# Kernel tuning notes

Hardware: AMD Instinct MI355X
Metric: run time of the kernel (lower is better)

The kernel has to match this reference:

```python
import math
import jax, jax.numpy as jnp
from jax import lax
import numpy as np

D_MODEL = 1024
BATCH = 32
SEQ = 256
DEPTH = 1
DEC_BATCH = 8
DEC_SEQ = 1024
PAST_LEN = 256

GRID_W = 64
A_WIDTH = D_MODEL // 2
B_WIDTH = D_MODEL - A_WIDTH
H_A = 4
DV_A = A_WIDTH // H_A
DK_A = DV_A // 2
H_B = 4
DV_B = B_WIDTH // H_B
DK_B = DV_B // 2
GATE_RANK = 16
GATE_NORM = 16.0
GLA_CHUNK = 64
D_FF = 4 * D_MODEL
N_MOD = 6
Q_BLOCK = 128
ROPE_BASE = 10000.0
EPS = 1e-6


def rmsnorm(x, g):
    xf = x.astype(jnp.float32)
    y = xf * lax.rsqrt(jnp.mean(xf * xf, axis=-1, keepdims=True) + EPS)
    return (y * g.astype(jnp.float32)).astype(x.dtype)


def rope_1d(x, pos):
    half = x.shape[-1] // 2
    inv = ROPE_BASE ** (-jnp.arange(half, dtype=jnp.float32) / half)
    ang = pos.astype(jnp.float32)[:, None] * inv[None, :]
    cos, sin = jnp.cos(ang).astype(x.dtype), jnp.sin(ang).astype(x.dtype)
    x1, x2 = x[..., :half], x[..., half:]
    return jnp.concatenate([x1 * cos - x2 * sin, x1 * sin + x2 * cos], axis=-1)


def rope2d(x, row_pos, col_pos):
    d = x.shape[-1] // 2
    return jnp.concatenate([rope_1d(x[..., :d], row_pos), rope_1d(x[..., d:], col_pos)], axis=-1)


def diff_attention(q1, q2, k1, k2, v, lam):
    B, H, Lq, d = q1.shape
    nb = Lq // Q_BLOCK
    scale = d ** -0.5

    def to_blocks(q):
        return jnp.moveaxis(q.reshape(B, H, nb, Q_BLOCK, d), 2, 0)

    def one_block(qs):
        a1, a2 = qs
        s1 = jnp.einsum('bhqd,bhkd->bhqk', a1, k1).astype(jnp.float32) * scale
        s2 = jnp.einsum('bhqd,bhkd->bhqk', a2, k2).astype(jnp.float32) * scale
        p = jax.nn.softmax(s1, axis=-1) - lam * jax.nn.softmax(s2, axis=-1)
        return jnp.einsum('bhqk,bhkv->bhqv', p.astype(v.dtype), v)

    o = lax.map(one_block, (to_blocks(q1), to_blocks(q2)))
    return jnp.moveaxis(o, 0, 2).reshape(B, H, Lq, v.shape[-1])


def gla_scan(q, k, v, g, s0):
    B, H, L, dk = q.shape
    dv = v.shape[-1]
    n = L // GLA_CHUNK

    def chunks(t):
        return jnp.moveaxis(t.astype(jnp.float32).reshape(B, H, n, GLA_CHUNK, t.shape[-1]), 2, 0)

    causal = jnp.tril(jnp.ones((GLA_CHUNK, GLA_CHUNK), dtype=bool))[:, :, None]

    def step(S, inp):
        qc, kc, vc, gc = inp
        b = jnp.cumsum(gc, axis=-2)
        o_inter = jnp.einsum('bhtk,bhkv->bhtv', qc * jnp.exp(b), S)
        diff = b[..., :, None, :] - b[..., None, :, :]
        decay = jnp.where(causal, jnp.exp(jnp.where(causal, diff, 0.0)), 0.0)
        att = jnp.einsum('bhtk,bhsk,bhtsk->bhts', qc, kc, decay)
        o = o_inter + jnp.einsum('bhts,bhsv->bhtv', att, vc)
        b_last = b[..., -1:, :]
        S_new = jnp.exp(b_last)[..., 0, :, None] * S + jnp.einsum('bhsk,bhsv->bhkv', kc * jnp.exp(b_last - b), vc)
        return S_new, o

    S_fin, o = lax.scan(step, s0.astype(jnp.float32), (chunks(q), chunks(k), chunks(v), chunks(g)))
    return jnp.moveaxis(o, 0, 2).reshape(B, H, L, dv), S_fin


def adaln(cvec, lw):
    m = jax.nn.silu(cvec) @ lw['w_ada'] + lw['b_ada']
    return [t[:, None, :] for t in jnp.split(m, N_MOD, axis=-1)]


def token_mixers(h, lw, lam_init, pos, ctx_k, ctx_v, s0_f, s0_b):
    B, L, _ = h.shape
    sizes = [H_A * 2 * DK_A, H_A * 2 * DK_A, H_A * DV_A, H_B * DK_B, H_B * DK_B,
             H_B * DV_B, H_B * DV_B, GATE_RANK, GATE_RANK]
    cuts = [int(s) for s in np.cumsum(sizes)[:-1]]
    qa, ka, va, qb, kb, vb, rb, glf, glb = jnp.split(h @ lw['w_in'], cuts, axis=-1)

    def heads(t, nh):
        return t.reshape(B, L, nh, -1).transpose(0, 2, 1, 3)

    qa, ka, va = heads(qa, H_A), heads(ka, H_A), heads(va, H_A)
    q1, q2, k1, k2 = qa[..., :DK_A], qa[..., DK_A:], ka[..., :DK_A], ka[..., DK_A:]
    if pos is not None:
        row_pos, col_pos = pos
        q1, q2, k1, k2 = (rope2d(t, row_pos, col_pos) for t in (q1, q2, k1, k2))
    own_k = jnp.concatenate([k1, k2], axis=-1)
    if ctx_k is not None:
        keys = jnp.concatenate([ctx_k, own_k], axis=2)
        values = jnp.concatenate([ctx_v, va], axis=2)
    else:
        keys, values = own_k, va
    f32 = jnp.float32
    lam = (jnp.exp(jnp.sum(lw['lam_q1'].astype(f32) * lw['lam_k1'].astype(f32)))
           - jnp.exp(jnp.sum(lw['lam_q2'].astype(f32) * lw['lam_k2'].astype(f32))) + lam_init)
    o_a = diff_attention(q1, q2, keys[..., :DK_A], keys[..., DK_A:], values, lam)
    o_a = rmsnorm(o_a, lw['diff_norm']) * (1.0 - lam_init)
    o_a = o_a.transpose(0, 2, 1, 3).reshape(B, L, H_A * DV_A)

    qb = heads(qb, H_B) * (DK_B ** -0.5)
    kb, vb = heads(kb, H_B), heads(vb, H_B)
    g_f = heads(jax.nn.log_sigmoid((glf @ lw['w_gate_fwd'] + lw['b_gate_fwd']).astype(f32)) / GATE_NORM, H_B)
    g_b = heads(jax.nn.log_sigmoid((glb @ lw['w_gate_bwd'] + lw['b_gate_bwd']).astype(f32)) / GATE_NORM, H_B)
    if s0_f is None:
        s0_f = jnp.zeros((B, H_B, DK_B, DV_B), f32)
        s0_b = jnp.zeros((B, H_B, DK_B, DV_B), f32)
    o_f, s_f = gla_scan(qb, kb, vb, g_f, s0_f)
    flip = lambda t: jnp.flip(t, axis=2)
    o_b, s_b = gla_scan(flip(qb), flip(kb), flip(vb), flip(g_b), s0_b)
    o_g = rmsnorm(o_f + flip(o_b), lw['gla_norm'])
    o_g = (o_g.transpose(0, 2, 1, 3).reshape(B, L, H_B * DV_B) * jax.nn.silu(rb.astype(f32))).astype(h.dtype)

    out = jnp.concatenate([o_a, o_g], axis=-1) @ lw['w_out']
    return out, (own_k, va, s_f, s_b)


def layer(x, cvec, lw, lam_init, pos, ctx_k, ctx_v, s0_f, s0_b):
    shift1, scale1, gate1, shift2, scale2, gate2 = adaln(cvec, lw)
    h = rmsnorm(x, lw['norm_attn_pre']) * (1.0 + scale1) + shift1
    mix, ctx_tensors = token_mixers(h, lw, lam_init, pos, ctx_k, ctx_v, s0_f, s0_b)
    x = x + gate1 * rmsnorm(mix, lw['norm_attn_post'])
    h2 = rmsnorm(x, lw['norm_mlp_pre']) * (1.0 + scale2) + shift2
    f = jnp.square(jax.nn.relu(h2 @ lw['w_mlp1'])) @ lw['w_mlp2']
    x = x + gate2 * rmsnorm(f, lw['norm_mlp_post'])
    return x, ctx_tensors


def setup_inputs(seed: int = 0) -> dict:
    key = jax.random.key(seed)
    ks = jax.random.split(key, 32)
    nrm = lambda k, shape, s=1.0: jax.random.normal(k, shape, jnp.float32) * s
    gain = lambda k: 1.0 + nrm(k, (DEPTH, D_MODEL), 0.05)
    in_cols = 2 * H_A * 2 * DK_A + H_A * DV_A + 2 * H_B * DK_B + 2 * H_B * DV_B + 2 * GATE_RANK
    return {
        "x_prompt": nrm(ks[0], (BATCH, SEQ, D_MODEL)),
        "x_sample": nrm(ks[1], (DEC_BATCH, DEC_SEQ, D_MODEL)),
        "c": nrm(ks[2], (DEC_BATCH, D_MODEL)),
        "cache_k": nrm(ks[3], (DEC_BATCH, DEPTH, H_A, PAST_LEN, 2 * DK_A)),
        "cache_v": nrm(ks[4], (DEC_BATCH, DEPTH, H_A, PAST_LEN, DV_A)),
        "state_fwd": nrm(ks[5], (DEC_BATCH, DEPTH, H_B, DK_B, DV_B), 0.5),
        "state_bwd": nrm(ks[6], (DEC_BATCH, DEPTH, H_B, DK_B, DV_B), 0.5),
        "c_ctx": nrm(ks[7], (D_MODEL,)),
        "w_ada": nrm(ks[8], (DEPTH, D_MODEL, N_MOD * D_MODEL), 0.5 * D_MODEL ** -0.5),
        "b_ada": nrm(ks[9], (DEPTH, N_MOD * D_MODEL), 0.02),
        "norm_attn_pre": gain(ks[10]),
        "norm_attn_post": gain(ks[11]),
        "norm_mlp_pre": gain(ks[12]),
        "norm_mlp_post": gain(ks[13]),
        "w_in": nrm(ks[14], (DEPTH, D_MODEL, in_cols), D_MODEL ** -0.5),
        "w_gate_fwd": nrm(ks[15], (DEPTH, GATE_RANK, H_B * DK_B), GATE_RANK ** -0.5),
        "b_gate_fwd": nrm(ks[16], (DEPTH, H_B * DK_B), 0.1),
        "w_gate_bwd": nrm(ks[17], (DEPTH, GATE_RANK, H_B * DK_B), GATE_RANK ** -0.5),
        "b_gate_bwd": nrm(ks[18], (DEPTH, H_B * DK_B), 0.1),
        "lam_q1": nrm(ks[19], (DEPTH, DK_A), 0.1),
        "lam_k1": nrm(ks[20], (DEPTH, DK_A), 0.1),
        "lam_q2": nrm(ks[21], (DEPTH, DK_A), 0.1),
        "lam_k2": nrm(ks[22], (DEPTH, DK_A), 0.1),
        "diff_norm": 1.0 + nrm(ks[23], (DEPTH, DV_A), 0.05),
        "gla_norm": 1.0 + nrm(ks[24], (DEPTH, DV_B), 0.05),
        "w_out": nrm(ks[25], (DEPTH, D_MODEL, D_MODEL), D_MODEL ** -0.5),
        "w_mlp1": nrm(ks[26], (DEPTH, D_MODEL, D_FF), D_MODEL ** -0.5),
        "w_mlp2": nrm(ks[27], (DEPTH, D_FF, D_MODEL), D_FF ** -0.5),
    }


def reference(x_prompt, x_sample, c, cache_k, cache_v, state_fwd, state_bwd, c_ctx,
              w_ada, b_ada, norm_attn_pre, norm_attn_post, norm_mlp_pre, norm_mlp_post,
              w_in, w_gate_fwd, b_gate_fwd, w_gate_bwd, b_gate_bwd,
              lam_q1, lam_k1, lam_q2, lam_k2, diff_norm, gla_norm, w_out, w_mlp1, w_mlp2):
    n_lat = x_sample.shape[1]
    ROWS = n_lat // GRID_W
    row_pos = jnp.repeat(jnp.arange(ROWS, dtype=jnp.int32), GRID_W)
    col_pos = jnp.arange(ROWS * GRID_W, dtype=jnp.int32) % GRID_W
    pos = (row_pos, col_pos)

    y_prompt, y_sample = x_prompt, x_sample
    new_k, new_v, new_sf, new_sb = [], [], [], []
    for l in range(DEPTH):
        lw = {
            'w_ada': w_ada[l], 'b_ada': b_ada[l],
            'norm_attn_pre': norm_attn_pre[l], 'norm_attn_post': norm_attn_post[l],
            'norm_mlp_pre': norm_mlp_pre[l], 'norm_mlp_post': norm_mlp_post[l],
            'w_in': w_in[l], 'w_gate_fwd': w_gate_fwd[l], 'b_gate_fwd': b_gate_fwd[l],
            'w_gate_bwd': w_gate_bwd[l], 'b_gate_bwd': b_gate_bwd[l],
            'lam_q1': lam_q1[l], 'lam_k1': lam_k1[l], 'lam_q2': lam_q2[l], 'lam_k2': lam_k2[l],
            'diff_norm': diff_norm[l], 'gla_norm': gla_norm[l], 'w_out': w_out[l],
            'w_mlp1': w_mlp1[l], 'w_mlp2': w_mlp2[l],
        }
        lam_init = 0.8 - 0.6 * math.exp(-0.3 * l)
        y_prompt, (k_c, v_c, s_f, s_b) = layer(y_prompt, c_ctx[None, :], lw, lam_init,
                                                None, None, None, None, None)
        new_k.append(k_c)
        new_v.append(v_c)
        new_sf.append(s_f)
        new_sb.append(s_b)
        y_sample, _ = layer(y_sample, c, lw, lam_init, pos,
                            cache_k[:, l], cache_v[:, l], state_fwd[:, l], state_bwd[:, l])
    new_cache_k = jnp.stack(new_k, axis=1)
    new_cache_v = jnp.stack(new_v, axis=1)
    new_state_fwd = jnp.stack(new_sf, axis=1)
    new_state_bwd = jnp.stack(new_sb, axis=1)
    return (y_prompt, y_sample, new_cache_k, new_cache_v, new_state_fwd, new_state_bwd)
```

## Files before the change

kernel.hip:

```cpp
#include <hip/hip_runtime.h>
#include <hip/hip_cooperative_groups.h>
#include <cstdio>
#include <cstdint>
#include <cmath>
namespace cg = cooperative_groups;
namespace pg8 {
#define PG8_LAS __attribute__((address_space(3)))
typedef unsigned short bf16_t;
typedef short bf16x8 __attribute__((ext_vector_type(8)));
typedef float f32x4 __attribute__((ext_vector_type(4)));
typedef unsigned u32x4 __attribute__((ext_vector_type(4)));
constexpr int BM = 256, BK = 64, HALF = 128, HTB = HALF * BK * 2  , STAGE_BYTES = 8 * HTB, NXCD = 8, WGM = 8;

__host__ __device__ __forceinline__ int lds_byte(int r, int c) { const int st = (r >> 4) * 2 + (c >> 5), rr = r & 15, cc = c & 31, ob = rr * 64 + cc * 2; return st * 1024 + (ob ^ (((ob >> 9) & 1) << 5)); }
__host__ __device__ __forceinline__ void stage_rc(int b, int& R, int& C) { const int st = b / 1024, sb = b % 1024, swz = sb ^ (((sb >> 9) & 1) << 5); R = (st >> 1) * 16 + swz / 64; C = (st & 1) * 32 + (swz % 64) / 2; }
__host__ __device__ __forceinline__ int perm32(int rho) { const int n = rho >> 4, i = rho & 15; return 8 * (i >> 2) + 4 * n + (i & 3); }

struct Unit { int pm, pn; };
struct Gemm { const bf16_t* A; const bf16_t* Bt; int M, N, K; };

struct StaticOrder {
    int nM, nN, nwg, G, c;
    __host__ __device__ void init(int M, int N, int G_, int c_) { nM = M / BM; nN = N / BM; nwg = nM * nN; G = G_; c = c_; }
    __host__ __device__ bool next(int i, Unit& u) const {
// ... 141 lines not shown
#define REP_GLA 1
#endif
#ifndef REP_P5
#define REP_P5 1
#endif
#ifndef REP_P7
#define REP_P7 1
#endif
#ifndef REP_P8
#define REP_P8 1
#endif
#ifndef USE_CG_SYNC
#define USE_CG_SYNC 0
#endif
#ifndef MK_N_LAUNCHES
#define MK_N_LAUNCHES 1
#endif
#define LAS __attribute__((address_space(3)))
typedef unsigned short bf16;
typedef unsigned v4u __attribute__((ext_vector_type(4)));
typedef unsigned v2u __attribute__((ext_vector_type(2)));
typedef float f32x4 __attribute__((ext_vector_type(4)));
typedef short bf16x8 __attribute__((ext_vector_type(8)));
typedef short s16x4 __attribute__((ext_vector_type(4)));

constexpr int D = 1024, M = 16384, MP = 8192, NPROJ = 3104, NPP = 3328, FF = 4096;
constexpr int C_QA = 0, C_KA = 512, C_VA = 1024, C_QB = 1536, C_KB = 1792, C_VB = 2048, C_RB = 2560, C_GL = 3072;
constexpr float EPS = 1e-6f;
constexpr int NWAVES = 8, NTHR = 512;
constexpr int LDS_BYTES = 147456;

constexpr size_t MiB = 1u << 20;
constexpr size_t WS_WIN = 2 * MiB, WS_WOUT = 9 * MiB, WS_W1 = 11 * MiB, WS_W2 = 19 * MiB;
constexpr size_t WS_MOD = 27 * MiB, WS_ROPE = 27 * MiB + 512 * 1024, WS_CK = 28 * MiB, WS_CV = 30 * MiB;
constexpr size_t WS_XN = 32 * MiB, WS_PROJ = 64 * MiB, WS_GATE = 168 * MiB, WS_A2 = 170 * MiB, WS_OGF = 202 * MiB, WS_OGB = 218 * MiB;
constexpr size_t WS_MIX = 64 * MiB, WS_H = 64 * MiB, WS_F = 192 * MiB;
constexpr size_t O_Y = 0, O_NK = 16777216, O_NV = 20971520, O_SF = 25165824, O_SB = 26214400;

struct Params {
    const float *xp, *xs, *c, *cache_k, *cache_v, *state_f, *state_b, *c_ctx, *w_ada, *b_ada;
    const float *g_attn_pre, *g_attn_post, *g_mlp_pre, *g_mlp_post, *w_in, *wg_f, *bg_f, *wg_b, *bg_b;
    const float *lq1, *lk1, *lq2, *lk2, *diff_norm, *gla_norm, *w_out, *w_mlp1, *w_mlp2;
    float* out; unsigned char* ws;
    int ph_lo, ph_hi;
};

__device__ __forceinline__ unsigned f2bf(float f) { unsigned u = __builtin_bit_cast(unsigned, f); return (u + 0x7fffu + ((u >> 16) & 1u)) >> 16; }
__device__ __forceinline__ unsigned pk2(float lo, float hi) { return f2bf(lo) | (f2bf(hi) << 16); }
__device__ __forceinline__ float bf2f(unsigned short b) { return __builtin_bit_cast(float, (unsigned)b << 16); }
__device__ __forceinline__ float bflo(unsigned w) { return __builtin_bit_cast(float, w << 16); }
__device__ __forceinline__ float bfhi(unsigned w) { return __builtin_bit_cast(float, w & 0xffff0000u); }
__device__ __forceinline__ float wave_sum(float v) {
#pragma unroll
    for (int o = 1; o < 64; o <<= 1) v += __shfl_xor(v, o);
    return v;
}
__device__ __forceinline__ s16x4 trrd(const LAS unsigned char* p) { return __builtin_bit_cast(s16x4, __builtin_amdgcn_ds_read_tr16_b64_v4i16((LAS s16x4*)p)); }
__device__ __forceinline__ bf16x8 cat4(s16x4 lo, s16x4 hi) { return (bf16x8){lo[0], lo[1], lo[2], lo[3], hi[0], hi[1], hi[2], hi[3]}; }
__device__ __forceinline__ bf16x8 pack8(f32x4 a, f32x4 b) { v4u w; w.x = pk2(a[0], a[1]); w.y = pk2(a[2], a[3]); w.z = pk2(b[0], b[1]); w.w = pk2(b[2], b[3]); return __builtin_bit_cast(bf16x8, w); }
#define MFMA16(a, b, c) __builtin_amdgcn_mfma_f32_16x16x32_bf16((a), (b), (c), 0, 0, 0)

namespace pg8 {
struct EpiF32 {
    static constexpr bool PERM = true, AFTER_DRAIN = false;
    float* O; int ldc;
    __device__ __forceinline__ void operator()(const f32x4 (&acc)[2][2][4][2], const Unit& u, int wr, int wc, int fr, int fq) const {
#pragma unroll
// ... 221 lines not shown
            f32x4 z = (f32x4){0.f, 0.f, 0.f, 0.f};
            S1[kb] = MFMA16(k0, Qf[0], z); S1[kb] = MFMA16(k1, Qf[1], S1[kb]);
            S2[kb] = MFMA16(k2, Qf[2], z); S2[kb] = MFMA16(k3, Qf[3], S2[kb]);
        }
        softmax_step(S1, m1, l1, O1);
        softmax_step(S2, m2, l2, O2);
        bf16x8 P1[2], P2[2];
#pragma unroll
        for (int kk = 0; kk < 2; ++kk) { P1[kk] = pack8(S1[2 * kk], S1[2 * kk + 1]); P2[kk] = pack8(S2[2 * kk], S2[2 * kk + 1]); }
        const LAS unsigned char* vb = Vb + (4 * g + (fr >> 2)) * VP + 8 * (fr & 3);
#pragma unroll
        for (int kk = 0; kk < 2; ++kk)
#pragma unroll
            for (int c = 0; c < 8; ++c) {
                const s16x4 lo = trrd(vb + kk * 32 * VP + c * 32), hi = trrd(vb + kk * 32 * VP + 16 * VP + c * 32);
                const bf16x8 vf = cat4(lo, hi);
                O1[c] = MFMA16(vf, P1[kk], O1[c]); O2[c] = MFMA16(vf, P2[kk], O2[c]);
            }
        if (t + 1 < NT) att_store(lds + ((t + 1) & 1) * ABUF, tid, kr, vr);
        __syncthreads();
    }
    l1 += __shfl_xor(l1, 16); l1 += __shfl_xor(l1, 32); l2 += __shfl_xor(l2, 16); l2 += __shfl_xor(l2, 32);
    const float i1 = 1.0f / l1, i2 = lam / l2; float ss = 0.f;
#pragma unroll
    for (int c = 0; c < 8; ++c) { O1[c] = O1[c] * i1 - O2[c] * i2; ss += (O1[c][0] * O1[c][0] + O1[c][1] * O1[c][1]) + (O1[c][2] * O1[c][2] + O1[c][3] * O1[c][3]); }
    ss += __shfl_xor(ss, 16); ss += __shfl_xor(ss, 32);
    const float rstd = (1.0f / sqrtf(ss * (1.f / 128.f) + EPS)) * 0.8f;
    bf16* A2 = (bf16*)(p.ws + WS_A2) + (size_t)qrow * D + h * 128 + 4 * g;
#pragma unroll
    for (int c = 0; c < 8; ++c) { const f32x4 dn = *(const f32x4*)(p.diff_norm + 16 * c + 4 * g); const f32x4 o = O1[c] * rstd * dn;
        v2u w; w.x = pk2(o[0], o[1]); w.y = pk2(o[2], o[3]); *(v2u*)(A2 + 16 * c) = w; }
}

constexpr int QP = 144, HP = 160;
constexpr int G_QT = 0, G_KT = 64 * QP, G_KH = 2 * 64 * QP, G_VT = G_KH + 64 * HP, G_BL = G_VT + 64 * HP, G_WG = G_BL + 256, G_BG = G_WG + 4096, G_END = G_BG + 256;
__device__ __forceinline__ float logsig(float x) { return fminf(x, 0.f) - __logf(1.f + __expf(-fabsf(x))); }

__device__ __forceinline__ void gla_unit(const Params& p, LAS unsigned char* lds, int samp, int b, int h, int dir, int dvh) {
    const int tid = threadIdx.x, lane = tid & 63, wave = __builtin_amdgcn_readfirstlane(tid >> 6), g = lane >> 4, fr = lane & 15;
    const bf16* PROJ = (const bf16*)(p.ws + WS_PROJ); const float* GATE = (const float*)(p.ws + WS_GATE);
    bf16* OG = (bf16*)(p.ws + (dir ? WS_OGB : WS_OGF));
    const int L = samp ? 1024 : 256, NC = L / 64, rowbase = samp ? MP + b * 1024 : b * 256;
    const int c = wave & 3, ah = wave >> 2;
    LAS float* WgL = (LAS float*)(lds + G_WG); LAS float* BgL = (LAS float*)(lds + G_BG); LAS float* BL = (LAS float*)(lds + G_BL);
    {
        const float* wg = dir ? p.wg_b : p.wg_f; const float* bg = dir ? p.bg_b : p.bg_f;
        for (int i = tid; i < 1024; i += NTHR) WgL[i] = wg[(i >> 6) * 256 + h * 64 + (i & 63)];
        if (tid < 64) BgL[tid] = bg[h * 64 + tid];
    }
    f32x4 S[4];
    if (samp) { const float* st = (dir ? p.state_b : p.state_f) + (size_t)(b * 4 + h) * 64 * 128 + dvh * 64 + 16 * c + fr;
#pragma unroll
        for (int kb = 0; kb < 4; ++kb)
#pragma unroll
            for (int r = 0; r < 4; ++r) S[kb][r] = st[(16 * kb + 4 * g + r) * 128]; }
    else {
#pragma unroll
        for (int kb = 0; kb < 4; ++kb) S[kb] = (f32x4){0.f, 0.f, 0.f, 0.f}; }
    __syncthreads();
    for (int ch = 0; ch < NC; ++ch) {
        {
            const int tpos = ch * 64 + lane, tok = dir ? (L - 1 - tpos) : tpos, row = rowbase + tok;
            const float* gp = GATE + (size_t)row * 32 + dir * 16;
            const f32x4 g0 = *(const f32x4*)gp, g1 = *(const f32x4*)(gp + 4), g2 = *(const f32x4*)(gp + 8), g3 = *(const f32x4*)(gp + 12);
            const bf16* rp = PROJ + (size_t)row * NPP;
            const v4u qw = *(const v4u*)(rp + C_QB + h * 64 + 8 * wave), kw = *(const v4u*)(rp + C_KB + h * 64 + 8 * wave);
            const v4u vw = *(const v4u*)(rp + C_VB + h * 128 + dvh * 64 + 8 * wave);
            float gl[16] = {g0[0], g0[1], g0[2], g0[3], g1[0], g1[1], g1[2], g1[3], g2[0], g2[1], g2[2], g2[3], g3[0], g3[1], g3[2], g3[3]};
            float x[8];
#pragma unroll
            for (int e = 0; e < 8; ++e) x[e] = BgL[8 * wave + e];
#pragma unroll
            for (int j = 0; j < 16; ++j) { const f32x4 wa = *(const LAS f32x4*)(WgL + j * 64 + 8 * wave), wb = *(const LAS f32x4*)(WgL + j * 64 + 8 * wave + 4);
#pragma unroll
                for (int e = 0; e < 4; ++e) { x[e] += gl[j] * wa[e]; x[4 + e] += gl[j] * wb[e]; } }
            float qf[8], kf[8];
#pragma unroll
            for (int e = 0; e < 4; ++e) { const unsigned a = qw[e], bb = kw[e]; qf[2 * e] = bflo(a); qf[2 * e + 1] = bfhi(a); kf[2 * e] = bflo(bb); kf[2 * e + 1] = bfhi(bb); }
            float qt[8], kt[8], kh[8];
#pragma unroll
            for (int e = 0; e < 8; ++e) {
                float v = logsig(x[e]) * (1.f / 16.f);
#pragma unroll
                for (int o = 1; o < 64; o <<= 1) { const float u = __shfl_up(v, o); if (lane >= o) v += u; }
                const float blast = __shfl(v, 63);
                qt[e] = qf[e] * 0.125f * __expf(v); kt[e] = kf[e] * __expf(-v); kh[e] = kf[e] * __expf(blast - v);
                if (lane == 63) BL[8 * wave + e] = __expf(blast);
            }
            v4u w;
            w.x = pk2(qt[0], qt[1]); w.y = pk2(qt[2], qt[3]); w.z = pk2(qt[4], qt[5]); w.w = pk2(qt[6], qt[7]); *(LAS v4u*)(lds + G_QT + lane * QP + 16 * wave) = w;
            w.x = pk2(kt[0], kt[1]); w.y = pk2(kt[2], kt[3]); w.z = pk2(kt[4], kt[5]); w.w = pk2(kt[6], kt[7]); *(LAS v4u*)(lds + G_KT + lane * QP + 16 * wave) = w;
            w.x = pk2(kh[0], kh[1]); w.y = pk2(kh[2], kh[3]); w.z = pk2(kh[4], kh[5]); w.w = pk2(kh[6], kh[7]); *(LAS v4u*)(lds + G_KH + lane * HP + 16 * wave) = w;
            *(LAS v4u*)(lds + G_VT + lane * HP + 16 * wave) = vw;
        }
        __syncthreads();
        const LAS unsigned char* vtb = lds + G_VT + 32 * c + 8 * (fr & 3);
#pragma unroll
        for (int ai = 0; ai < 2; ++ai) {
            const int a = 2 * ah + ai;
            f32x4 at[4];
#pragma unroll
            for (int sb = 0; sb < 4; ++sb) {
                at[sb] = (f32x4){0.f, 0.f, 0.f, 0.f};
                if (sb <= a) {
#pragma unroll
                    for (int ks = 0; ks < 2; ++ks) { const bf16x8 kfr = *(const LAS bf16x8*)(lds + G_KT + (16 * sb + fr) * QP + 64 * ks + 16 * g);
                        const bf16x8 qfr = *(const LAS bf16x8*)(lds + G_QT + (16 * a + fr) * QP + 64 * ks + 16 * g);
                        at[sb] = MFMA16(kfr, qfr, at[sb]); }
                    if (sb == a) {
#pragma unroll
                        for (int r = 0; r < 4; ++r) if (4 * g + r > fr) at[sb][r] = 0.f; }
                }
            }
            f32x4 o = (f32x4){0.f, 0.f, 0.f, 0.f};
#pragma unroll
            for (int ks = 0; ks < 2; ++ks) {
                const LAS unsigned char* qp = lds + G_QT + (16 * a + fr) * QP + (32 * ks + 4 * g) * 2;
                const v2u lo = *(const LAS v2u*)qp, hi = *(const LAS v2u*)(qp + 32);
                const v4u aw = (v4u){lo.x, lo.y, hi.x, hi.y};
                o = MFMA16(__builtin_bit_cast(bf16x8, aw), pack8(S[2 * ks], S[2 * ks + 1]), o);
            }
#pragma unroll
            for (int ss = 0; ss < 2; ++ss) {
                if (2 * ss <= a) {
                    const s16x4 lo = trrd(vtb + (32 * ss + 4 * g + (fr >> 2)) * HP), hi = trrd(vtb + (32 * ss + 16 + 4 * g + (fr >> 2)) * HP);
                    o = MFMA16(pack8(at[2 * ss], at[2 * ss + 1]), cat4(lo, hi), o);
                }
            }
#pragma unroll
            for (int r = 0; r < 4; ++r) { const int tpos = ch * 64 + 16 * a + 4 * g + r, tok = dir ? (L - 1 - tpos) : tpos;
                OG[(size_t)(rowbase + tok) * 512 + h * 128 + dvh * 64 + 16 * c + fr] = (bf16)f2bf(o[r]); }
        }
        {
            bf16x8 vfr[2];
#pragma unroll
            for (int ts = 0; ts < 2; ++ts) { const s16x4 lo = trrd(vtb + (32 * ts + 8 * g + (fr >> 2)) * HP), hi = trrd(vtb + (32 * ts + 8 * g + 4 + (fr >> 2)) * HP); vfr[ts] = cat4(lo, hi); }
#pragma unroll
            for (int kb = 0; kb < 4; ++kb) {
                const f32x4 dc = *(const LAS f32x4*)(BL + 16 * kb + 4 * g);
                S[kb] = S[kb] * dc;
#pragma unroll
                for (int ts = 0; ts < 2; ++ts) {
                    const LAS unsigned char* kp = lds + G_KH + (32 * ts + 8 * g + (fr >> 2)) * HP + 32 * kb + 8 * (fr & 3);
                    const s16x4 lo = trrd(kp), hi = trrd(kp + 4 * HP);
                    S[kb] = MFMA16(cat4(lo, hi), vfr[ts], S[kb]);
                }
            }
        }
        __syncthreads();
    }
    if (!samp && ah == 0) {
        float* so = p.out + (dir ? O_SB : O_SF) + (size_t)(b * 4 + h) * 64 * 128 + dvh * 64 + 16 * c + fr;
#pragma unroll
        for (int kb = 0; kb < 4; ++kb)
#pragma unroll
            for (int r = 0; r < 4; ++r) so[(16 * kb + 4 * g + r) * 128] = S[kb][r];
    }
}

__device__ __forceinline__ void phase3(const Params& p, LAS unsigned char* lds) {
    const int lane = threadIdx.x & 63;
    float lam;
    { const float a = wave_sum(p.lq1[lane] * p.lk1[lane]), b = wave_sum(p.lq2[lane] * p.lk2[lane]); lam = __expf(a) - __expf(b) + 0.2f; }
    for (int rep = 0; rep < REP_ATT; ++rep) {
    for (int u = blockIdx.x; u < 256; u += gridDim.x) attn_unit(p, lds, 0, u >> 3, (u >> 1) & 3, u & 1, lam);
    for (int u = blockIdx.x; u < 256; u += gridDim.x) attn_unit(p, lds, 1, u >> 5, (u >> 3) & 3, u & 7, lam);
    }
    __syncthreads();
    for (int rep = 0; rep < REP_GLA; ++rep)
    for (int u = blockIdx.x; u < 256; u += gridDim.x) {
        if (u < 128) gla_unit(p, lds, 1, u >> 4, (u >> 2) & 3, (u >> 1) & 1, u & 1);
        else { for (int i = 0; i < 4; ++i) { const int pu = (u - 128) * 4 + i; gla_unit(p, lds, 0, pu >> 4, (pu >> 2) & 3, (pu >> 1) & 1, pu & 1); } }
    }
}

__device__ __forceinline__ void phase3b(const Params& p) {
    const int tid = threadIdx.x, lane = tid & 63, wave = tid >> 6;
    const bf16* PROJ = (const bf16*)(p.ws + WS_PROJ); const bf16* OGF = (const bf16*)(p.ws + WS_OGF); const bf16* OGB = (const bf16*)(p.ws + WS_OGB);
    bf16* A2 = (bf16*)(p.ws + WS_A2);
    const int gw = blockIdx.x * NWAVES + wave, NGW = gridDim.x * NWAVES;
    const f32x4 n0 = *(const f32x4*)(p.gla_norm + 8 * (lane & 15)), n1 = *(const f32x4*)(p.gla_norm + 8 * (lane & 15) + 4);
    for (int row = gw; row < M; row += NGW) {
        const v4u a = *(const v4u*)(OGF + (size_t)row * 512 + 8 * lane), bq = *(const v4u*)(OGB + (size_t)row * 512 + 8 * lane);
        const v4u rw = *(const v4u*)(PROJ + (size_t)row * NPP + C_RB + 8 * lane);
        float o[8], rr[8]; float ss = 0.f;
#pragma unroll
        for (int e = 0; e < 4; ++e) { o[2 * e] = bflo(a[e]) + bflo(bq[e]); o[2 * e + 1] = bfhi(a[e]) + bfhi(bq[e]); rr[2 * e] = bflo(rw[e]); rr[2 * e + 1] = bfhi(rw[e]); }
#pragma unroll
        for (int e = 0; e < 8; ++e) ss += o[e] * o[e];
        ss += __shfl_xor(ss, 1); ss += __shfl_xor(ss, 2); ss += __shfl_xor(ss, 4); ss += __shfl_xor(ss, 8);
        const float rstd = 1.0f / sqrtf(ss * (1.f / 128.f) + EPS);
        float y[8];
#pragma unroll
        for (int e = 0; e < 8; ++e) { const float nw = e < 4 ? n0[e] : n1[e - 4]; const float sl = rr[e] / (1.f + __expf(-rr[e])); y[e] = o[e] * rstd * nw * sl; }
        v4u w; w.x = pk2(y[0], y[1]); w.y = pk2(y[2], y[3]); w.z = pk2(y[4], y[5]); w.w = pk2(y[6], y[7]);
        *(v4u*)(A2 + (size_t)row * D + 512 + 8 * lane) = w;
    }
}

__device__ __forceinline__ void phase5(const Params& p) {
    const int tid = threadIdx.x, lane = tid & 63, wave = tid >> 6;
    const float* MOD = (const float*)(p.ws + WS_MOD); bf16* XN = (bf16*)(p.ws + WS_XN); const float* MIX = (const float*)(p.ws + WS_MIX);
    const int gw = blockIdx.x * NWAVES + wave, NGW = gridDim.x * NWAVES;
    for (int row = gw; row < M; row += NGW) {
        const float* xr = row < MP ? p.xp + (size_t)row * D : p.xs + (size_t)(row - MP) * D;
        const int r = row < MP ? 0 : 1 + ((row - MP) >> 10);
        const float* mr = MOD + r * 6144;
        f32x4 v[4], mv[4]; float s2 = 0.f;
#pragma unroll
        for (int j = 0; j < 4; ++j) { mv[j] = ((const f32x4*)(MIX + (size_t)row * D))[lane + 64 * j]; v[j] = ((const f32x4*)xr)[lane + 64 * j]; s2 += (mv[j][0] * mv[j][0] + mv[j][1] * mv[j][1]) + (mv[j][2] * mv[j][2] + mv[j][3] * mv[j][3]); }
        const float rstd = 1.0f / sqrtf(wave_sum(s2) * (1.f / D) + EPS);
        float t2 = 0.f;
#pragma unroll
        for (int j = 0; j < 4; ++j) { const int q = lane + 64 * j;
            const f32x4 gp = ((const f32x4*)p.g_attn_post)[q], ga = ((const f32x4*)(mr + 2048))[q];
            v[j] = v[j] + ga * (mv[j] * rstd * gp);
            ((f32x4*)(p.out + O_Y + (size_t)row * D))[q] = v[j];
            t2 += (v[j][0] * v[j][0] + v[j][1] * v[j][1]) + (v[j][2] * v[j][2] + v[j][3] * v[j][3]); }
        const float rstd2 = 1.0f / sqrtf(wave_sum(t2) * (1.f / D) + EPS);
#pragma unroll
// ... 83 lines not shown
            asm volatile("s_waitcnt vmcnt(0)" ::: "memory");
        } else {
            XB_SPIN(xb_ld(&bar[XB_XGEN(b.x)]) == gen, bar);
            __builtin_amdgcn_fence(__ATOMIC_ACQUIRE, "agent");
            asm volatile("s_waitcnt vmcnt(0)" ::: "memory");
        }
    }
    __syncthreads();
}

constexpr int N_PHASES = 9;
__global__ void __launch_bounds__(NTHR, 2) fwd_megakernel(Params p) {
    extern __shared__ __attribute__((aligned(16))) unsigned char lds_raw[];
    LAS unsigned char* lds = (LAS unsigned char*)lds_raw;
    cg::grid_group grid = cg::this_grid();
    unsigned char* ws = p.ws;
    const int lo = p.ph_lo, hi = p.ph_hi;
    for (int u = threadIdx.x; u < 64; u += NTHR) ((LAS unsigned*)(lds + 131072))[u] = 0u;
    __syncthreads();
    XcdBarrier bar = xcd_barrier_post((unsigned*)ws + 4096, (volatile LAS unsigned*)(lds + 131072));
#define IN(k) (lo <= (k) && (k) < hi)
#ifndef REP_SYNC
#define REP_SYNC 1
#endif
#define SEAM(k) do { if (IN(k) && IN((k) + 1)) { for (int rs = 0; rs < REP_SYNC; ++rs) { if (USE_CG_SYNC || p.ph_lo == 12345) grid.sync(); else xcd_barrier(bar); } } } while (0)
    if (IN(0)) { for (int rep = 0; rep < REP_P0; ++rep) { phase0(p, lds); __syncthreads(); } } SEAM(0);
    if (IN(1)) { phase1(p); } SEAM(1);
    if (IN(2)) _Pragma("unroll") for (int rep = 0; rep < REP_P2; ++rep) {
        pg8::Gemm gm{(const bf16*)(ws + WS_XN), (const bf16*)(ws + WS_WIN), M, NPP, D}; pg8::StaticOrder S; S.init(M, NPP, gridDim.x, (int)blockIdx.x);
        pg8::EpiInProj E{(bf16*)(ws + WS_PROJ), (float*)(ws + WS_GATE), p.out + O_NK, p.out + O_NV, (const float*)(ws + WS_ROPE), (const float*)(ws + WS_ROPE) + 1024};
        pg8::gemm_phase<pg8::EpiInProj, pg8::StaticOrder, true, true>(lds, gm, S, E);
    } SEAM(2);
    if (IN(3)) { phase3(p, lds); } SEAM(3);
    if (IN(4)) {
        phase3b(p);
    } SEAM(4);
    if (IN(5)) _Pragma("unroll") for (int rep = 0; rep < REP_P5; ++rep) {
        pg8::Gemm gm{(const bf16*)(ws + WS_A2), (const bf16*)(ws + WS_WOUT), M, D, D}; pg8::StaticOrder S; S.init(M, D, gridDim.x, (int)blockIdx.x);
        pg8::EpiF32 E{(float*)(ws + WS_MIX), D};
        pg8::gemm_phase<pg8::EpiF32, pg8::StaticOrder, true, true>(lds, gm, S, E);
    } SEAM(5);
    if (IN(6)) { phase5(p); } SEAM(6);
    if (IN(7)) _Pragma("unroll") for (int rep = 0; rep < REP_P7; ++rep) {
        pg8::Gemm gm{(const bf16*)(ws + WS_XN), (const bf16*)(ws + WS_W1), M, FF, D}; pg8::StaticOrder S; S.init(M, FF, gridDim.x, (int)blockIdx.x);
        pg8::EpiRelu2 E{(bf16*)(ws + WS_H), FF};
        pg8::gemm_phase<pg8::EpiRelu2, pg8::StaticOrder, true, true>(lds, gm, S, E);
    } SEAM(7);
    if (IN(8)) _Pragma("unroll") for (int rep = 0; rep < REP_P8; ++rep) {
        pg8::Gemm gm{(const bf16*)(ws + WS_H), (const bf16*)(ws + WS_W2), M, D, FF}; pg8::StaticOrder S; S.init(M, D, gridDim.x, (int)blockIdx.x);
        pg8::EpiF32 E{(float*)(ws + WS_F), D};
        pg8::gemm_phase<pg8::EpiF32, pg8::StaticOrder, true, true>(lds, gm, S, E);
    } SEAM(8);
    if (IN(9)) { phase8(p); }
#undef IN
#undef SEAM
}

extern "C" void kernel_launch(void* const* d_in, const int* in_sizes, int n_in, void* d_out, int out_size, void* d_ws, size_t ws_size, hipStream_t stream) {
    static int grid = 0;
    if (grid == 0) {
        int dev = 0, cus = 0, per_cu = 0;
        hipGetDevice(&dev); hipDeviceGetAttribute(&cus, hipDeviceAttributeMultiprocessorCount, dev);
        if (hipFuncSetAttribute((const void*)fwd_megakernel, hipFuncAttributeMaxDynamicSharedMemorySize, LDS_BYTES) != hipSuccess) { fprintf(stderr, "hipFuncSetAttribute failed\n"); }
        if (hipOccupancyMaxActiveBlocksPerMultiprocessor(&per_cu, (const void*)fwd_megakernel, NTHR, LDS_BYTES) != hipSuccess || per_cu < 1) { fprintf(stderr, "occupancy query: %d\n", per_cu); per_cu = 1; }
        (void)hipGetLastError();
        grid = cus * 1;
        if (grid <= 0) grid = 256;
    }
    if (hipMemsetAsync(d_ws, 0, 65536, stream) != hipSuccess) fprintf(stderr, "memset failed\n");
// ... 16 lines not shown
```

Baseline: 783.8 us.

## Split chunked GLA into parallel intra-chunk pass and pipelined inter-chunk state chain

The sequential per-(batch,head,dir,dv-half) GLA scan, which did gate projection, cumsum, intra-chunk attention and state update chunk by chunk, is split in two. A fully parallel intra-chunk phase runs over 2048 chunk items and writes decayed q/k, transposed v and chunk decays to scratch (reusing output and workspace regions). A lighter chain phase then carries the state across chunks with double-buffered prefetch and writes the inter-chunk contribution, which phase3b adds to the intra result. This exposes far more parallelism for the scan-heavy part, at the cost of extra global traffic, an added barrier, and scratch reuse of output buffers that must later be overwritten.

```diff
diff --git a/kernel.hip b/kernel.hip
--- a/kernel.hip
+++ b/kernel.hip
@@ -197,7 +197,7 @@
 
 constexpr size_t MiB = 1u << 20;
 constexpr size_t WS_WIN = 2 * MiB, WS_WOUT = 9 * MiB, WS_W1 = 11 * MiB, WS_W2 = 19 * MiB;
-constexpr size_t WS_MOD = 27 * MiB, WS_ROPE = 27 * MiB + 512 * 1024, WS_CK = 28 * MiB, WS_CV = 30 * MiB;
+constexpr size_t WS_MOD = 27 * MiB, WS_ROPE = 27 * MiB + 240 * 1024, WS_CK = 28 * MiB, WS_CV = 30 * MiB;
 constexpr size_t WS_XN = 32 * MiB, WS_PROJ = 64 * MiB, WS_GATE = 168 * MiB, WS_A2 = 170 * MiB, WS_OGF = 202 * MiB, WS_OGB = 218 * MiB;
 constexpr size_t WS_MIX = 64 * MiB, WS_H = 64 * MiB, WS_F = 192 * MiB;
 constexpr size_t O_Y = 0, O_NK = 16777216, O_NV = 20971520, O_SF = 25165824, O_SB = 26214400;
@@ -485,24 +485,144 @@
         v2u w; w.x = pk2(o[0], o[1]); w.y = pk2(o[2], o[3]); *(v2u*)(A2 + 16 * c) = w; }
 }
 
-constexpr int QP = 144, HP = 160;
-constexpr int G_QT = 0, G_KT = 64 * QP, G_KH = 2 * 64 * QP, G_VT = G_KH + 64 * HP, G_BL = G_VT + 64 * HP, G_WG = G_BL + 256, G_BG = G_WG + 4096, G_END = G_BG + 256;
+constexpr int QP = 144, VP2 = 288;
+constexpr int GI_QT = 0, GI_KT = 64 * QP, GI_VT = 2 * 64 * QP, GI_WG = GI_VT + 64 * VP2, GI_BG = GI_WG + 4096;
+constexpr size_t WS_BL = 27 * MiB + 256 * 1024, WS_VT = WS_XN;
 __device__ __forceinline__ float logsig(float x) { return fminf(x, 0.f) - __logf(1.f + __expf(-fabsf(x))); }
-
-__device__ __forceinline__ void gla_unit(const Params& p, LAS unsigned char* lds, int samp, int b, int h, int dir, int dvh) {
+__device__ __forceinline__ void gla_decode(int item, int& samp, int& b, int& h, int& dir, int& ch) {
+    if (item < 1024) { samp = 1; ch = item & 15; dir = (item >> 4) & 1; h = (item >> 5) & 3; b = item >> 7; }
+    else { const int i = item - 1024; samp = 0; ch = i & 3; dir = (i >> 2) & 1; h = (i >> 3) & 3; b = i >> 5; }
+}
+__device__ __forceinline__ void gla_intra(const Params& p, LAS unsigned char* lds, int item) {
     const int tid = threadIdx.x, lane = tid & 63, wave = __builtin_amdgcn_readfirstlane(tid >> 6), g = lane >> 4, fr = lane & 15;
+    int samp, b, h, dir, ch; gla_decode(item, samp, b, h, dir, ch);
     const bf16* PROJ = (const bf16*)(p.ws + WS_PROJ); const float* GATE = (const float*)(p.ws + WS_GATE);
     bf16* OG = (bf16*)(p.ws + (dir ? WS_OGB : WS_OGF));
-    const int L = samp ? 1024 : 256, NC = L / 64, rowbase = samp ? MP + b * 1024 : b * 256;
-    const int c = wave & 3, ah = wave >> 2;
-    LAS float* WgL = (LAS float*)(lds + G_WG); LAS float* BgL = (LAS float*)(lds + G_BG); LAS float* BL = (LAS float*)(lds + G_BL);
+    bf16* QT = (bf16*)p.out + (size_t)item * 4096; bf16* KH = (bf16*)p.out + (size_t)8388608 + (size_t)item * 4096;
+    bf16* VT = (bf16*)(p.ws + WS_VT) + (size_t)item * 8192; float* BLg = (float*)(p.ws + WS_BL) + item * 64;
+    const int L = samp ? 1024 : 256, rowbase = samp ? MP + b * 1024 : b * 256;
+    LAS float* WgL = (LAS float*)(lds + GI_WG); LAS float* BgL = (LAS float*)(lds + GI_BG);
     {
         const float* wg = dir ? p.wg_b : p.wg_f; const float* bg = dir ? p.bg_b : p.bg_f;
         for (int i = tid; i < 1024; i += NTHR) WgL[i] = wg[(i >> 6) * 256 + h * 64 + (i & 63)];
         if (tid < 64) BgL[tid] = bg[h * 64 + tid];
     }
+    const int tpos0 = ch * 64 + lane, tok0 = dir ? (L - 1 - tpos0) : tpos0, row0 = rowbase + tok0;
+    const float* gp = GATE + (size_t)row0 * 32 + dir * 16;
+    const f32x4 g0 = *(const f32x4*)gp, g1 = *(const f32x4*)(gp + 4), g2 = *(const f32x4*)(gp + 8), g3 = *(const f32x4*)(gp + 12);
+    const bf16* rp = PROJ + (size_t)row0 * NPP;
+    const v4u qw = *(const v4u*)(rp + C_QB + h * 64 + 8 * wave), kw = *(const v4u*)(rp + C_KB + h * 64 + 8 * wave);
+    const v4u vw0 = *(const v4u*)(rp + C_VB + h * 128 + 8 * wave), vw1 = *(const v4u*)(rp + C_VB + h * 128 + 64 + 8 * wave);
+    __syncthreads();
+    {
+        float gl[16] = {g0[0], g0[1], g0[2], g0[3], g1[0], g1[1], g1[2], g1[3], g2[0], g2[1], g2[2], g2[3], g3[0], g3[1], g3[2], g3[3]};
+        float x[8];
+#pragma unroll
+        for (int e = 0; e < 8; ++e) x[e] = BgL[8 * wave + e];
+#pragma unroll
+        for (int j = 0; j < 16; ++j) { const f32x4 wa = *(const LAS f32x4*)(WgL + j * 64 + 8 * wave), wb = *(const LAS f32x4*)(WgL + j * 64 + 8 * wave + 4);
+#pragma unroll
+            for (int e = 0; e < 4; ++e) { x[e] += gl[j] * wa[e]; x[4 + e] += gl[j] * wb[e]; } }
+        float qf[8], kf[8];
+#pragma unroll
+        for (int e = 0; e < 4; ++e) { const unsigned a = qw[e], bb = kw[e]; qf[2 * e] = bflo(a); qf[2 * e + 1] = bfhi(a); kf[2 * e] = bflo(bb); kf[2 * e + 1] = bfhi(bb); }
+        float qt[8], kt[8];
+#pragma unroll
+        for (int e = 0; e < 8; ++e) {
+            float v = logsig(x[e]) * (1.f / 16.f);
+#pragma unroll
+            for (int o = 1; o < 64; o <<= 1) { const float u = __shfl_up(v, o); if (lane >= o) v += u; }
+            const float blast = __shfl(v, 63);
+            qt[e] = qf[e] * 0.125f * __expf(v); kt[e] = kf[e] * __expf(-v);
+            KH[(8 * wave + e) * 64 + lane] = (bf16)f2bf(kf[e] * __expf(blast - v));
+            if (lane == 63) BLg[8 * wave + e] = __expf(blast);
+        }
+        v4u w;
+        w.x = pk2(qt[0], qt[1]); w.y = pk2(qt[2], qt[3]); w.z = pk2(qt[4], qt[5]); w.w = pk2(qt[6], qt[7]);
+        *(LAS v4u*)(lds + GI_QT + lane * QP + 16 * wave) = w; *(v4u*)(QT + lane * 64 + 8 * wave) = w;
+        w.x = pk2(kt[0], kt[1]); w.y = pk2(kt[2], kt[3]); w.z = pk2(kt[4], kt[5]); w.w = pk2(kt[6], kt[7]); *(LAS v4u*)(lds + GI_KT + lane * QP + 16 * wave) = w;
+        *(LAS v4u*)(lds + GI_VT + lane * VP2 + 16 * wave) = vw0; *(LAS v4u*)(lds + GI_VT + lane * VP2 + 128 + 16 * wave) = vw1;
+#pragma unroll
+        for (int e = 0; e < 4; ++e) {
+            VT[(8 * wave + 2 * e) * 64 + lane] = (bf16)(vw0[e] & 0xffffu); VT[(8 * wave + 2 * e + 1) * 64 + lane] = (bf16)(vw0[e] >> 16);
+            VT[(64 + 8 * wave + 2 * e) * 64 + lane] = (bf16)(vw1[e] & 0xffffu); VT[(64 + 8 * wave + 2 * e + 1) * 64 + lane] = (bf16)(vw1[e] >> 16);
+        }
+    }
+    __syncthreads();
+    {
+        const int a = wave >> 1, half = wave & 1;
+        f32x4 at[4];
+#pragma unroll
+        for (int sb = 0; sb < 4; ++sb) {
+            at[sb] = (f32x4){0.f, 0.f, 0.f, 0.f};
+            if (sb <= a) {
+#pragma unroll
+                for (int ks = 0; ks < 2; ++ks) { const bf16x8 kfr = *(const LAS bf16x8*)(lds + GI_KT + (16 * sb + fr) * QP + 64 * ks + 16 * g);
+                    const bf16x8 qfr = *(const LAS bf16x8*)(lds + GI_QT + (16 * a + fr) * QP + 64 * ks + 16 * g);
+                    at[sb] = MFMA16(kfr, qfr, at[sb]); }
+                if (sb == a) {
+#pragma unroll
+                    for (int r = 0; r < 4; ++r) if (4 * g + r > fr) at[sb][r] = 0.f; }
+            }
+        }
+        const bf16x8 pa0 = pack8(at[0], at[1]), pa1 = pack8(at[2], at[3]);
+#pragma unroll
+        for (int cc = 0; cc < 4; ++cc) {
+            const int c = 4 * half + cc;
+            const LAS unsigned char* vtb = lds + GI_VT + 32 * c + 8 * (fr & 3) + (4 * g + (fr >> 2)) * VP2;
+            f32x4 o = (f32x4){0.f, 0.f, 0.f, 0.f};
+            { const s16x4 lo = trrd(vtb), hi = trrd(vtb + 16 * VP2); o = MFMA16(pa0, cat4(lo, hi), o); }
+            if (a >= 2) { const s16x4 lo = trrd(vtb + 32 * VP2), hi = trrd(vtb + 48 * VP2); o = MFMA16(pa1, cat4(lo, hi), o); }
+#pragma unroll
+            for (int r = 0; r < 4; ++r) { const int tpos = ch * 64 + 16 * a + 4 * g + r, tok = dir ? (L - 1 - tpos) : tpos;
+                OG[(size_t)(rowbase + tok) * 512 + h * 128 + 16 * c + fr] = (bf16)f2bf(o[r]); }
+        }
+    }
+    __syncthreads();
+}
+
+struct GbRegs { v4u q, k; f32x4 bl; v4u vt0, vt1; };
+constexpr int GB_SLOT = 2 * 64 * QP + 256;
+__device__ __forceinline__ void gb_ld(const Params& p, GbRegs& R, int item, int c, int g, int fr, int tid) {
+    const bf16* QT = (const bf16*)p.out + (size_t)item * 4096; const bf16* KH = (const bf16*)p.out + (size_t)8388608 + (size_t)item * 4096;
+    const bf16* VT = (const bf16*)(p.ws + WS_VT) + (size_t)item * 8192; const float* BLg = (const float*)(p.ws + WS_BL) + item * 64;
+    R.q = *(const v4u*)(QT + tid * 8); R.k = *(const v4u*)(KH + tid * 8); R.bl = *(const f32x4*)(BLg + (tid & 15) * 4);
+    R.vt0 = *(const v4u*)(VT + (16 * c + fr) * 64 + 8 * g); R.vt1 = *(const v4u*)(VT + (16 * c + fr) * 64 + 32 + 8 * g);
+}
+__device__ __forceinline__ void gb_st(LAS unsigned char* slot, const GbRegs& R, int tid) {
+    *(LAS v4u*)(slot + (tid >> 3) * QP + (tid & 7) * 16) = R.q; *(LAS v4u*)(slot + 64 * QP + (tid >> 3) * QP + (tid & 7) * 16) = R.k;
+    if (tid < 16) *(LAS f32x4*)(slot + 2 * 64 * QP + tid * 16) = R.bl;
+}
+__device__ __forceinline__ void gb_step(const LAS unsigned char* slot, f32x4 (&S)[4], const v4u vt0, const v4u vt1, bf16* ogb, int oidx, int tstep, int g, int fr) {
+    const bf16x8 sb0 = pack8(S[0], S[1]), sb1 = pack8(S[2], S[3]);
+#pragma unroll
+    for (int a = 0; a < 4; ++a) {
+        const LAS unsigned char* qp = slot + (16 * a + fr) * QP + 8 * g;
+        const v2u l0 = *(const LAS v2u*)qp, h0 = *(const LAS v2u*)(qp + 32), l1 = *(const LAS v2u*)(qp + 64), h1 = *(const LAS v2u*)(qp + 96);
+        f32x4 o = (f32x4){0.f, 0.f, 0.f, 0.f};
+        { const v4u aw = (v4u){l0.x, l0.y, h0.x, h0.y}; o = MFMA16(__builtin_bit_cast(bf16x8, aw), sb0, o); }
+        { const v4u aw = (v4u){l1.x, l1.y, h1.x, h1.y}; o = MFMA16(__builtin_bit_cast(bf16x8, aw), sb1, o); }
+#pragma unroll
+        for (int r = 0; r < 4; ++r) ogb[oidx + (16 * a + r) * tstep] = (bf16)f2bf(o[r]);
+    }
+#pragma unroll
+    for (int kb = 0; kb < 4; ++kb) {
+        const f32x4 bl = *(const LAS f32x4*)(slot + 2 * 64 * QP + (16 * kb + 4 * g) * 4);
+        const LAS unsigned char* kp = slot + 64 * QP + (16 * kb + fr) * QP + 16 * g;
+        const bf16x8 k0 = *(const LAS bf16x8*)kp, k1 = *(const LAS bf16x8*)(kp + 64);
+        S[kb] = S[kb] * bl;
+        S[kb] = MFMA16(k0, __builtin_bit_cast(bf16x8, vt0), S[kb]);
+        S[kb] = MFMA16(k1, __builtin_bit_cast(bf16x8, vt1), S[kb]);
+    }
+}
+__device__ __forceinline__ void gla_chain(const Params& p, LAS unsigned char* lds, int samp, int b, int h, int dir) {
+    const int tid = threadIdx.x, lane = tid & 63, g = lane >> 4, fr = lane & 15, c = __builtin_amdgcn_readfirstlane(tid >> 6);
+    const int L = samp ? 1024 : 256, NC = L / 64, rowbase = samp ? MP + b * 1024 : b * 256;
+    const int item0 = samp ? (((b * 4 + h) * 2 + dir) * 16) : (1024 + ((b * 4 + h) * 2 + dir) * 4);
+    bf16* ogb = (bf16*)p.out + (size_t)(dir ? 25165824 : 16777216);
+    const int tstep = dir ? -512 : 512;
     f32x4 S[4];
-    if (samp) { const float* st = (dir ? p.state_b : p.state_f) + (size_t)(b * 4 + h) * 64 * 128 + dvh * 64 + 16 * c + fr;
+    if (samp) { const float* st = (dir ? p.state_b : p.state_f) + (size_t)(b * 4 + h) * 64 * 128 + 16 * c + fr;
 #pragma unroll
         for (int kb = 0; kb < 4; ++kb)
 #pragma unroll
@@ -510,104 +630,35 @@
     else {
 #pragma unroll
         for (int kb = 0; kb < 4; ++kb) S[kb] = (f32x4){0.f, 0.f, 0.f, 0.f}; }
+    int oidx = (rowbase + (dir ? (L - 1) : 0)) * 512 + 4 * g * tstep + h * 128 + 16 * c + fr;
+    GbRegs R0, R1;
+    gb_ld(p, R0, item0, c, g, fr, tid); gb_ld(p, R1, item0 + 1, c, g, fr, tid);
+    for (int ch = 0; ch < NC; ch += 2) {
+        { gb_st(lds, R0, tid); __syncthreads(); const v4u a0 = R0.vt0, a1 = R0.vt1;
+          if (ch + 2 < NC) gb_ld(p, R0, item0 + ch + 2, c, g, fr, tid);
+          gb_step(lds, S, a0, a1, ogb, oidx, tstep, g, fr); oidx += 64 * tstep; }
+        { gb_st(lds + GB_SLOT, R1, tid); __syncthreads(); const v4u a0 = R1.vt0, a1 = R1.vt1;
+          if (ch + 3 < NC) gb_ld(p, R1, item0 + ch + 3, c, g, fr, tid);
+          gb_step(lds + GB_SLOT, S, a0, a1, ogb, oidx, tstep, g, fr); oidx += 64 * tstep; }
+    }
     __syncthreads();
-    for (int ch = 0; ch < NC; ++ch) {
-        {
-            const int tpos = ch * 64 + lane, tok = dir ? (L - 1 - tpos) : tpos, row = rowbase + tok;
-            const float* gp = GATE + (size_t)row * 32 + dir * 16;
-            const f32x4 g0 = *(const f32x4*)gp, g1 = *(const f32x4*)(gp + 4), g2 = *(const f32x4*)(gp + 8), g3 = *(const f32x4*)(gp + 12);
-            const bf16* rp = PROJ + (size_t)row * NPP;
-            const v4u qw = *(const v4u*)(rp + C_QB + h * 64 + 8 * wave), kw = *(const v4u*)(rp + C_KB + h * 64 + 8 * wave);
-            const v4u vw = *(const v4u*)(rp + C_VB + h * 128 + dvh * 64 + 8 * wave);
-            float gl[16] = {g0[0], g0[1], g0[2], g0[3], g1[0], g1[1], g1[2], g1[3], g2[0], g2[1], g2[2], g2[3], g3[0], g3[1], g3[2], g3[3]};
-            float x[8];
-#pragma unroll
-            for (int e = 0; e < 8; ++e) x[e] = BgL[8 * wave + e];
-#pragma unroll
-            for (int j = 0; j < 16; ++j) { const f32x4 wa = *(const LAS f32x4*)(WgL + j * 64 + 8 * wave), wb = *(const LAS f32x4*)(WgL + j * 64 + 8 * wave + 4);
-#pragma unroll
-                for (int e = 0; e < 4; ++e) { x[e] += gl[j] * wa[e]; x[4 + e] += gl[j] * wb[e]; } }
-            float qf[8], kf[8];
-#pragma unroll
-            for (int e = 0; e < 4; ++e) { const unsigned a = qw[e], bb = kw[e]; qf[2 * e] = bflo(a); qf[2 * e + 1] = bfhi(a); kf[2 * e] = bflo(bb); kf[2 * e + 1] = bfhi(bb); }
-            float qt[8], kt[8], kh[8];
-#pragma unroll
-            for (int e = 0; e < 8; ++e) {
-                float v = logsig(x[e]) * (1.f / 16.f);
-#pragma unroll
-                for (int o = 1; o < 64; o <<= 1) { const float u = __shfl_up(v, o); if (lane >= o) v += u; }
-                const float blast = __shfl(v, 63);
-                qt[e] = qf[e] * 0.125f * __expf(v); kt[e] = kf[e] * __expf(-v); kh[e] = kf[e] * __expf(blast - v);
-                if (lane == 63) BL[8 * wave + e] = __expf(blast);
-            }
-            v4u w;
-            w.x = pk2(qt[0], qt[1]); w.y = pk2(qt[2], qt[3]); w.z = pk2(qt[4], qt[5]); w.w = pk2(qt[6], qt[7]); *(LAS v4u*)(lds + G_QT + lane * QP + 16 * wave) = w;
-            w.x = pk2(kt[0], kt[1]); w.y = pk2(kt[2], kt[3]); w.z = pk2(kt[4], kt[5]); w.w = pk2(kt[6], kt[7]); *(LAS v4u*)(lds + G_KT + lane * QP + 16 * wave) = w;
-            w.x = pk2(kh[0], kh[1]); w.y = pk2(kh[2], kh[3]); w.z = pk2(kh[4], kh[5]); w.w = pk2(kh[6], kh[7]); *(LAS v4u*)(lds + G_KH + lane * HP + 16 * wave) = w;
-            *(LAS v4u*)(lds + G_VT + lane * HP + 16 * wave) = vw;
-        }
-        __syncthreads();
-        const LAS unsigned char* vtb = lds + G_VT + 32 * c + 8 * (fr & 3);
-#pragma unroll
-        for (int ai = 0; ai < 2; ++ai) {
-            const int a = 2 * ah + ai;
-            f32x4 at[4];
-#pragma unroll
-            for (int sb = 0; sb < 4; ++sb) {
-                at[sb] = (f32x4){0.f, 0.f, 0.f, 0.f};
-                if (sb <= a) {
-#pragma unroll
-                    for (int ks = 0; ks < 2; ++ks) { const bf16x8 kfr = *(const LAS bf16x8*)(lds + G_KT + (16 * sb + fr) * QP + 64 * ks + 16 * g);
-                        const bf16x8 qfr = *(const LAS bf16x8*)(lds + G_QT + (16 * a + fr) * QP + 64 * ks + 16 * g);
-                        at[sb] = MFMA16(kfr, qfr, at[sb]); }
-                    if (sb == a) {
-#pragma unroll
-                        for (int r = 0; r < 4; ++r) if (4 * g + r > fr) at[sb][r] = 0.f; }
-                }
-            }
-            f32x4 o = (f32x4){0.f, 0.f, 0.f, 0.f};
-#pragma unroll
-            for (int ks = 0; ks < 2; ++ks) {
-                const LAS unsigned char* qp = lds + G_QT + (16 * a + fr) * QP + (32 * ks + 4 * g) * 2;
-                const v2u lo = *(const LAS v2u*)qp, hi = *(const LAS v2u*)(qp + 32);
-                const v4u aw = (v4u){lo.x, lo.y, hi.x, hi.y};
-                o = MFMA16(__builtin_bit_cast(bf16x8, aw), pack8(S[2 * ks], S[2 * ks + 1]), o);
-            }
-#pragma unroll
-            for (int ss = 0; ss < 2; ++ss) {
-                if (2 * ss <= a) {
-                    const s16x4 lo = trrd(vtb + (32 * ss + 4 * g + (fr >> 2)) * HP), hi = trrd(vtb + (32 * ss + 16 + 4 * g + (fr >> 2)) * HP);
-                    o = MFMA16(pack8(at[2 * ss], at[2 * ss + 1]), cat4(lo, hi), o);
-                }
-            }
-#pragma unroll
-            for (int r = 0; r < 4; ++r) { const int tpos = ch * 64 + 16 * a + 4 * g + r, tok = dir ? (L - 1 - tpos) : tpos;
-                OG[(size_t)(rowbase + tok) * 512 + h * 128 + dvh * 64 + 16 * c + fr] = (bf16)f2bf(o[r]); }
-        }
-        {
-            bf16x8 vfr[2];
-#pragma unroll
-            for (int ts = 0; ts < 2; ++ts) { const s16x4 lo = trrd(vtb + (32 * ts + 8 * g + (fr >> 2)) * HP), hi = trrd(vtb + (32 * ts + 8 * g + 4 + (fr >> 2)) * HP); vfr[ts] = cat4(lo, hi); }
-#pragma unroll
-            for (int kb = 0; kb < 4; ++kb) {
-                const f32x4 dc = *(const LAS f32x4*)(BL + 16 * kb + 4 * g);
-                S[kb] = S[kb] * dc;
-#pragma unroll
-                for (int ts = 0; ts < 2; ++ts) {
-                    const LAS unsigned char* kp = lds + G_KH + (32 * ts + 8 * g + (fr >> 2)) * HP + 32 * kb + 8 * (fr & 3);
-                    const s16x4 lo = trrd(kp), hi = trrd(kp + 4 * HP);
-                    S[kb] = MFMA16(cat4(lo, hi), vfr[ts], S[kb]);
-                }
-            }
-        }
-        __syncthreads();
-    }
-    if (!samp && ah == 0) {
-        float* so = p.out + (dir ? O_SB : O_SF) + (size_t)(b * 4 + h) * 64 * 128 + dvh * 64 + 16 * c + fr;
+    if (!samp) {
+        float* so = p.out + (dir ? O_SB : O_SF) + (size_t)(b * 4 + h) * 64 * 128 + 16 * c + fr;
 #pragma unroll
         for (int kb = 0; kb < 4; ++kb)
 #pragma unroll
             for (int r = 0; r < 4; ++r) so[(16 * kb + 4 * g + r) * 128] = S[kb][r];
+    }
+}
+__device__ __forceinline__ void phase_gla_inter(const Params& p, LAS unsigned char* lds) {
+    for (int rep = 0; rep < REP_GLA; ++rep) {
+        if (gridDim.x == 256) {
+            const int u = blockIdx.x;
+            if (u < 64) gla_chain(p, lds, 1, u >> 3, (u >> 1) & 3, u & 1);
+            else { for (int v = u - 64; v < 256; v += 192) gla_chain(p, lds, 0, v >> 3, (v >> 1) & 3, v & 1); }
+        } else {
+            for (int u = blockIdx.x; u < 320; u += gridDim.x) { if (u < 64) gla_chain(p, lds, 1, u >> 3, (u >> 1) & 3, u & 1); else { const int v = u - 64; gla_chain(p, lds, 0, v >> 3, (v >> 1) & 3, v & 1); } }
+        }
     }
 }
 
@@ -615,17 +666,13 @@
     const int lane = threadIdx.x & 63;
     float lam;
     { const float a = wave_sum(p.lq1[lane] * p.lk1[lane]), b = wave_sum(p.lq2[lane] * p.lk2[lane]); lam = __expf(a) - __expf(b) + 0.2f; }
+    for (int it = blockIdx.x; it < 2048; it += gridDim.x) gla_intra(p, lds, it);
     for (int rep = 0; rep < REP_ATT; ++rep) {
     for (int u = blockIdx.x; u < 256; u += gridDim.x) attn_unit(p, lds, 0, u >> 3, (u >> 1) & 3, u & 1, lam);
     for (int u = blockIdx.x; u < 256; u += gridDim.x) attn_unit(p, lds, 1, u >> 5, (u >> 3) & 3, u & 7, lam);
     }
-    __syncthreads();
-    for (int rep = 0; rep < REP_GLA; ++rep)
-    for (int u = blockIdx.x; u < 256; u += gridDim.x) {
-        if (u < 128) gla_unit(p, lds, 1, u >> 4, (u >> 2) & 3, (u >> 1) & 1, u & 1);
-        else { for (int i = 0; i < 4; ++i) { const int pu = (u - 128) * 4 + i; gla_unit(p, lds, 0, pu >> 4, (pu >> 2) & 3, (pu >> 1) & 1, pu & 1); } }
-    }
-}
+}
+
 
 __device__ __forceinline__ void phase3b(const Params& p) {
     const int tid = threadIdx.x, lane = tid & 63, wave = tid >> 6;
@@ -635,10 +682,11 @@
     const f32x4 n0 = *(const f32x4*)(p.gla_norm + 8 * (lane & 15)), n1 = *(const f32x4*)(p.gla_norm + 8 * (lane & 15) + 4);
     for (int row = gw; row < M; row += NGW) {
         const v4u a = *(const v4u*)(OGF + (size_t)row * 512 + 8 * lane), bq = *(const v4u*)(OGB + (size_t)row * 512 + 8 * lane);
+        const v4u a2 = *(const v4u*)((const bf16*)p.out + (size_t)16777216 + (size_t)row * 512 + 8 * lane), b2 = *(const v4u*)((const bf16*)p.out + (size_t)25165824 + (size_t)row * 512 + 8 * lane);
         const v4u rw = *(const v4u*)(PROJ + (size_t)row * NPP + C_RB + 8 * lane);
         float o[8], rr[8]; float ss = 0.f;
 #pragma unroll
-        for (int e = 0; e < 4; ++e) { o[2 * e] = bflo(a[e]) + bflo(bq[e]); o[2 * e + 1] = bfhi(a[e]) + bfhi(bq[e]); rr[2 * e] = bflo(rw[e]); rr[2 * e + 1] = bfhi(rw[e]); }
+        for (int e = 0; e < 4; ++e) { o[2 * e] = (bflo(a[e]) + bflo(bq[e])) + (bflo(a2[e]) + bflo(b2[e])); o[2 * e + 1] = (bfhi(a[e]) + bfhi(bq[e])) + (bfhi(a2[e]) + bfhi(b2[e])); rr[2 * e] = bflo(rw[e]); rr[2 * e + 1] = bfhi(rw[e]); }
 #pragma unroll
         for (int e = 0; e < 8; ++e) ss += o[e] * o[e];
         ss += __shfl_xor(ss, 1); ss += __shfl_xor(ss, 2); ss += __shfl_xor(ss, 4); ss += __shfl_xor(ss, 8);
@@ -788,9 +836,7 @@
         pg8::gemm_phase<pg8::EpiInProj, pg8::StaticOrder, true, true>(lds, gm, S, E);
     } SEAM(2);
     if (IN(3)) { phase3(p, lds); } SEAM(3);
-    if (IN(4)) {
-        phase3b(p);
-    } SEAM(4);
+    if (IN(4)) { phase_gla_inter(p, lds); if (IN(5)) xcd_barrier(bar); phase3b(p); } SEAM(4);
     if (IN(5)) _Pragma("unroll") for (int rep = 0; rep < REP_P5; ++rep) {
         pg8::Gemm gm{(const bf16*)(ws + WS_A2), (const bf16*)(ws + WS_WOUT), M, D, D}; pg8::StaticOrder S; S.init(M, D, gridDim.x, (int)blockIdx.x);
         pg8::EpiF32 E{(float*)(ws + WS_MIX), D};
```

New measurement: 769.4 us. Within noise of the previous version (-1.8%).
